# Optimization experiments

Hardware: AMD Instinct MI355X
Metric: run time of the kernel (lower is better)

Reference implementation:

```python
import math
import jax
import jax.numpy as jnp
from jax import lax

D_MODEL = 1024
BATCH = 8
SEQ = 2048
DEPTH = 1
DEC_BATCH = 128
DEC_SEQ = 8

RW_HEAD = 64
RW_HEADS = D_MODEL // 128
RW_DIM = RW_HEADS * RW_HEAD
RW_DECAY_LORA = 64
RW_A_LORA = 64
RW_GATE_LORA = 128
RW_LN_EPS = 64e-5
RW_COLS = 3 * RW_DIM + RW_DECAY_LORA + RW_A_LORA + RW_GATE_LORA
SSM_DIM = D_MODEL
SSM_HEAD = 64
SSM_HEADS = SSM_DIM // SSM_HEAD
SSM_GROUPS = 2
SSM_STATE = 128
SSM_CONV = 4
SSM_CHUNK = 128
SSM_CONV_DIM = SSM_DIM + 2 * SSM_GROUPS * SSM_STATE
SSM_COLS = SSM_DIM + SSM_CONV_DIM + SSM_HEADS
GATE_COLS = 2 * D_MODEL
IN_COLS = RW_COLS + SSM_COLS + GATE_COLS
PEER_HEADS = 8
PEER_NKEYS = 128
PEER_EXPERTS = PEER_NKEYS * PEER_NKEYS
PEER_TOPK = 16
PEER_DKEY = 256
PEER_BLOCK = 128
NORM_EPS = 1e-6


def _rmsnorm(x, g):
    xf = x.astype(jnp.float32)
    y = xf * lax.rsqrt(jnp.mean(xf * xf, axis=-1, keepdims=True) + NORM_EPS)
    return (y * g.astype(jnp.float32)).astype(x.dtype)


def _seg_decay(a):
    L = a.shape[-1]
    cs = jnp.cumsum(a, axis=-1)
    seg = cs[..., :, None] - cs[..., None, :]
    mask = jnp.tril(jnp.ones((L, L), dtype=bool))
    return jnp.exp(jnp.where(mask, seg, -jnp.inf))


def _rwkv7(p, p_prev, s0, mu, w0, w2, a0, a2, g2, k_k, k_a, r_k, ln_w, ln_b):
    f32 = jnp.float32
    B, T, _ = p.shape
    prev = jnp.concatenate([p_prev[:, None], p[:, :-1]], axis=1)
    q = p + (prev - p) * mu
    o = 0
    r = q[..., o:o + RW_DIM]; o += RW_DIM
    k = q[..., o:o + RW_DIM]; o += RW_DIM
    v = q[..., o:o + RW_DIM]; o += RW_DIM
    lw = q[..., o:o + RW_DECAY_LORA]; o += RW_DECAY_LORA
    la = q[..., o:o + RW_A_LORA]; o += RW_A_LORA
    lg = q[..., o:o + RW_GATE_LORA]
    w = -jax.nn.softplus(-(w0 + jnp.tanh(lw) @ w2).astype(f32)) - 0.5
    decay = jnp.exp(-jnp.exp(w))
    a = jax.nn.sigmoid((a0 + la @ a2).astype(f32))
    g = (jax.nn.sigmoid(lg) @ g2).astype(f32)
    hs = lambda t: t.reshape(B, T, RW_HEADS, RW_HEAD).astype(f32)
    r, k, v, decay, a = hs(r), hs(k), hs(v), hs(decay), hs(a)
    kk = k * k_k.reshape(RW_HEADS, RW_HEAD).astype(f32)
    kk = kk / jnp.maximum(jnp.sqrt(jnp.sum(kk * kk, axis=-1, keepdims=True)), 1e-12)
    k = k * (1.0 + (a - 1.0) * k_a.reshape(RW_HEADS, RW_HEAD).astype(f32))

    def step(S, inp):
        r_t, d_t, k_t, v_t, kk_t, b_t = inp
        sk = jnp.einsum('bhvk,bhk->bhv', S, kk_t)
        S = S * d_t[:, :, None, :] - sk[..., None] * b_t[:, :, None, :] + v_t[..., None] * k_t[:, :, None, :]
        return S, jnp.einsum('bhvk,bhk->bhv', S, r_t)

    tm = lambda t: jnp.moveaxis(t, 1, 0)
    sT, y = lax.scan(step, s0.astype(f32), (tm(r), tm(decay), tm(k), tm(v), tm(kk), tm(kk * a)))
    y = jnp.moveaxis(y, 0, 1)
    mean = jnp.mean(y, axis=-1, keepdims=True)
    var = jnp.mean(jnp.square(y - mean), axis=-1, keepdims=True)
    yn = ((y - mean) * lax.rsqrt(var + RW_LN_EPS)).reshape(B, T, RW_DIM)
    yn = yn * ln_w.astype(f32) + ln_b.astype(f32)
    bonus = (jnp.sum(r * k * r_k.astype(f32), axis=-1, keepdims=True) * v).reshape(B, T, RW_DIM)
    out = ((yn + bonus) * g).astype(p.dtype)
    return out, sT.astype(s0.dtype)


def _ssd(X, dA, Bm, Cm, h0):
    Bsz, T, H, P = X.shape
    G, N = Bm.shape[2], Bm.shape[3]
    J = H // G
    L = math.gcd(T, SSM_CHUNK)
    nc = T // L
    X = X.reshape(Bsz, nc, L, G, J, P)
    a = jnp.transpose(dA.reshape(Bsz, nc, L, G, J), (0, 3, 4, 1, 2))
    Bc = Bm.reshape(Bsz, nc, L, G, N)
    Cc = Cm.reshape(Bsz, nc, L, G, N)
    cs = jnp.cumsum(a, axis=-1)
    cb = jnp.einsum('bclgn,bcsgn->bgcls', Cc, Bc)
    y_diag = jnp.einsum('bgcls,bgjcls,bcsgjp->bclgjp', cb, _seg_decay(a), X)
    decay_states = jnp.exp(cs[..., -1:] - cs)
    states = jnp.einsum('bclgn,bgjcl,bclgjp->bcgjpn', Bc, decay_states, X)
    states = jnp.concatenate([h0.reshape(Bsz, 1, G, J, P, N), states], axis=1)
    chunk_a = jnp.pad(cs[..., -1], ((0, 0), (0, 0), (0, 0), (1, 0)))
    new_states = jnp.einsum('bgjzc,bcgjpn->bzgjpn', _seg_decay(chunk_a), states)
    y_off = jnp.einsum('bclgn,bcgjpn,bgjcl->bclgjp', Cc, new_states[:, :-1], jnp.exp(cs))
    y = (y_diag + y_off).reshape(Bsz, T, H, P)
    return y, new_states[:, -1].reshape(Bsz, H, P, N)


def _mamba2(p, conv_buf, h0, conv_w, conv_b, dt_bias, A_log, D_skip, norm_w):
    f32 = jnp.float32
    B, T, _ = p.shape
    z = p[..., :SSM_DIM]
    xbc = p[..., SSM_DIM:SSM_DIM + SSM_CONV_DIM]
    dt = p[..., SSM_DIM + SSM_CONV_DIM:]
    full = jnp.concatenate([conv_buf.astype(p.dtype), xbc], axis=1)
    new_buf = full[:, -(SSM_CONV - 1):]
    conv = conv_b + full[:, 0:T] * conv_w[0]
    for j in range(1, SSM_CONV):
        conv = conv + full[:, j:j + T] * conv_w[j]
    xbc = jax.nn.silu(conv)
    gn = SSM_GROUPS * SSM_STATE
    xs = xbc[..., :SSM_DIM].reshape(B, T, SSM_HEADS, SSM_HEAD).astype(f32)
    Bm = xbc[..., SSM_DIM:SSM_DIM + gn].reshape(B, T, SSM_GROUPS, SSM_STATE).astype(f32)
    Cm = xbc[..., SSM_DIM + gn:].reshape(B, T, SSM_GROUPS, SSM_STATE).astype(f32)
    dt = jax.nn.softplus((dt + dt_bias).astype(f32))
    A = -jnp.exp(A_log.astype(f32))
    y, hT = _ssd(xs * dt[..., None], dt * A, Bm, Cm, h0.astype(f32))
    y = y + xs * D_skip.astype(f32)[:, None]
    y = y.reshape(B, T, SSM_DIM) * jax.nn.silu(z.astype(f32))
    yg = y.reshape(B, T, SSM_GROUPS, SSM_DIM // SSM_GROUPS)
    yg = yg * lax.rsqrt(jnp.mean(yg * yg, axis=-1, keepdims=True) + NORM_EPS)
    out = (yg.reshape(B, T, SSM_DIM) * norm_w.astype(f32)).astype(p.dtype)
    return out, new_buf.astype(conv_buf.dtype), hT.astype(h0.dtype)


def _peer(xn, wq, keys, u, v):
    B, T, D = xn.shape
    n = B * T
    n_pad = -(-n // PEER_BLOCK) * PEER_BLOCK
    xt = jnp.pad(xn.reshape(n, D), ((0, n_pad - n), (0, 0))).reshape(n_pad // PEER_BLOCK, PEER_BLOCK, D)

    def block(xb):
        q = (xb @ wq).reshape(PEER_BLOCK, PEER_HEADS, 2, PEER_DKEY // 2)
        s = jnp.einsum('thpd,hpkd->thpk', q, keys).astype(jnp.float32)
        s1, i1 = lax.top_k(s[:, :, 0], PEER_TOPK)
        s2, i2 = lax.top_k(s[:, :, 1], PEER_TOPK)
        cand = (s1[..., :, None] + s2[..., None, :]).reshape(PEER_BLOCK, PEER_HEADS, PEER_TOPK * PEER_TOPK)
        sc, ic = lax.top_k(cand, PEER_TOPK)
        e1 = jnp.take_along_axis(i1, ic // PEER_TOPK, axis=-1)
        e2 = jnp.take_along_axis(i2, ic % PEER_TOPK, axis=-1)
        idx = e1 * PEER_NKEYS + e2
        gate = jax.nn.softmax(sc, axis=-1)
        act = jax.nn.gelu(jnp.einsum('td,thkd->thk', xb, u[idx]).astype(jnp.float32), approximate=False)
        return jnp.einsum('thk,thkd->td', (gate * act).astype(xb.dtype), v[idx])

    out = lax.map(block, xt)
    return out.reshape(n_pad, D)[:n].reshape(B, T, D)


def _layer(x, c, shift0, wkv0, conv0, ssm0, lp):
    f32 = jnp.float32
    mod = jax.nn.silu(c) @ lp['w_ada'] + lp['b_ada']
    sh1, sc1, gt1, sh2, sc2, gt2 = jnp.split(mod, 6, axis=-1)
    xn = _rmsnorm(x, lp['norm1_g']) * (1 + sc1[:, None]) + sh1[:, None]
    proj = xn @ lp['w_in']
    p_rw = proj[..., :RW_COLS]
    p_ssm = proj[..., RW_COLS:RW_COLS + SSM_COLS]
    p_gate = proj[..., RW_COLS + SSM_COLS:]
    p_prev = shift0.astype(x.dtype) @ lp['w_in'][:, :RW_COLS]
    o_a, wkvT = _rwkv7(p_rw, p_prev, wkv0, lp['rw_mu'], lp['rw_w0'], lp['rw_w2'], lp['rw_a0'], lp['rw_a2'],
                       lp['rw_g2'], lp['rw_k_k'], lp['rw_k_a'], lp['rw_r_k'], lp['rw_ln_w'], lp['rw_ln_b'])
    o_b, convT, ssmT = _mamba2(p_ssm, conv0, ssm0, lp['ssm_conv_w'], lp['ssm_conv_b'], lp['ssm_dt_bias'],
                               lp['ssm_A_log'], lp['ssm_D'], lp['ssm_norm_w'])
    g = jax.nn.sigmoid(p_gate.astype(f32)).astype(x.dtype)
    merged = g[..., :D_MODEL] * (o_a @ lp['w_pa']) + g[..., D_MODEL:] * (o_b @ lp['w_pb'])
    x = x + gt1[:, None] * (merged @ lp['w_out'])
    xn2 = _rmsnorm(x, lp['norm2_g']) * (1 + sc2[:, None]) + sh2[:, None]
    x = x + gt2[:, None] * _peer(xn2, lp['peer_wq'], lp['peer_keys'], lp['peer_u'], lp['peer_v'])
    return x, xn[:, -1].astype(shift0.dtype), wkvT, convT, ssmT


def _trunk(x, c, shift, wkv, conv, ssm, params, final_g, w_ada_f, b_ada_f):
    n_sh, n_wkv, n_conv, n_ssm = [], [], [], []
    for l in range(DEPTH):
        lp = {name: arr[l] for name, arr in params.items()}
        x, s_sh, s_wkv, s_conv, s_ssm = _layer(x, c, shift[l], wkv[l], conv[l], ssm[l], lp)
        n_sh.append(s_sh); n_wkv.append(s_wkv); n_conv.append(s_conv); n_ssm.append(s_ssm)
    fm = jax.nn.silu(c) @ w_ada_f + b_ada_f
    shf, scf = jnp.split(fm, 2, axis=-1)
    y = _rmsnorm(x, final_g) * (1 + scf[:, None]) + shf[:, None]
    return y, jnp.stack(n_sh), jnp.stack(n_wkv), jnp.stack(n_conv), jnp.stack(n_ssm)


def setup_inputs(seed: int = 0) -> dict:
    key = jax.random.key(seed)
    ks = iter(jax.random.split(key, 48))
    f32 = jnp.float32
    nrm = lambda shape, scale: jax.random.normal(next(ks), shape, f32) * scale
    uni = lambda shape, lo, hi: jax.random.uniform(next(ks), shape, f32, lo, hi)
    L = DEPTH
    dt0 = jnp.exp(uni((L, SSM_HEADS), math.log(1e-3), math.log(1e-1)))
    return {
# ... rest of the reference not shown
```

## Files before the change

kernel.hip:

```cpp
#include <hip/hip_runtime.h>
#include <hip/hip_cooperative_groups.h>
#include <cstdio>
namespace cg = cooperative_groups;

#ifndef MEGA
#define MEGA 1
#endif

typedef unsigned short u16;
typedef __attribute__((ext_vector_type(8))) short bf16x8;
typedef __attribute__((ext_vector_type(4))) float f32x4;

__device__ __forceinline__ int opaque_tid() { int t = threadIdx.x; asm volatile("" : "+v"(t)); return t; }
#define TIDX opaque_tid()

constexpr int D = 1024;
constexpr int NP = 16384, NS = 1024, NT = NP + NS, NSEQ = 136;
constexpr int NROWS = NT + 128;
constexpr int PCOLS = 4368;
constexpr int INCOLS = 6416;
constexpr int C_LW = 1536, C_LA = 1600, C_LG = 1664, C_Z = 1792, C_XBC = 2816, C_DT = 4352;
constexpr int G_A = 4368, G_B = 5392;
constexpr size_t O_Y = 0, O_PSHIFT = 17825792, O_PWKV = 17833984, O_PCONV = 18096128, O_PSSM = 18132992,
                 O_SSHIFT = 19181568, O_SWKV = 19312640, O_SCONV = 23506944, O_SSSM = 24096768;
// ... 60 lines not shown
  return x;
}

__device__ __forceinline__ const float* xrow(const P& p, int n) {
  return n < NP ? p.x_prompt + (size_t)n * D : p.x_sample + (size_t)(n - NP) * D;
}
__device__ __forceinline__ void tok2seq(int n, int& seq, int& t, int& T) {
  if (n < NP) { seq = n >> 11; t = n & 2047; T = 2048; }
  else { int m = n - NP; seq = 8 + (m >> 3); t = m & 7; T = 8; }
}
__device__ __forceinline__ float* seq_out(float* out, int seq, size_t op, size_t os, size_t per) {
  return seq < 8 ? out + op + (size_t)seq * per : out + os + (size_t)(seq - 8) * per;
}

constexpr int LROW = 144;
template <bool DEEP = true>
__device__ __forceinline__ void gemm_tile(const u16* __restrict__ A, int lda, int m0, const u16* __restrict__ Bt,
                                          int ldb, int n0, int K, f32x4 (&acc)[4][4], char* smem) {
  char* sA = smem;
  char* sB = smem + 128 * LROW;
  const int tid = TIDX, lane = tid & 63, wid = tid >> 6, wr = wid >> 1, wc = wid & 1, fr = lane & 15,
            fq = lane >> 4;
  uint4 ra0, ra1, ra2, ra3, rb0, rb1, rb2, rb3;
  uint4 sa0, sa1, sa2, sa3, sb0, sb1, sb2, sb3;
  const int nk = K / 64;
  const int lrow = tid >> 3, lch = tid & 7;
  const u16* gA = A + (size_t)(m0 + lrow) * lda + lch * 8;
  const u16* gB = Bt + (size_t)(n0 + lrow) * ldb + lch * 8;
#define GLOAD(x0, x1, x2, x3, y0, y1, y2, y3, kt)                   \
  {                                                                 \
    x0 = *(const uint4*)(gA + (kt) * 64);                           \
    x1 = *(const uint4*)(gA + (size_t)32 * lda + (kt) * 64);        \
    x2 = *(const uint4*)(gA + (size_t)64 * lda + (kt) * 64);        \
    x3 = *(const uint4*)(gA + (size_t)96 * lda + (kt) * 64);        \
    y0 = *(const uint4*)(gB + (kt) * 64);                           \
    y1 = *(const uint4*)(gB + (size_t)32 * ldb + (kt) * 64);        \
    y2 = *(const uint4*)(gB + (size_t)64 * ldb + (kt) * 64);        \
    y3 = *(const uint4*)(gB + (size_t)96 * ldb + (kt) * 64);        \
  }
#define LSTORE(x0, x1, x2, x3, y0, y1, y2, y3)                      \
  {                                                                 \
    char* wa = sA + lrow * LROW + lch * 16;                         \
    char* wb = sB + lrow * LROW + lch * 16;                         \
    *(uint4*)(wa) = x0; *(uint4*)(wa + 32 * LROW) = x1; *(uint4*)(wa + 64 * LROW) = x2; *(uint4*)(wa + 96 * LROW) = x3; \
    *(uint4*)(wb) = y0; *(uint4*)(wb + 32 * LROW) = y1; *(uint4*)(wb + 64 * LROW) = y2; *(uint4*)(wb + 96 * LROW) = y3; \
  }
#define COMPUTE_TILE()                                                                                                   \
  {                                                                                                                      \
    _Pragma("unroll") for (int s = 0; s < 2; s++) {                                                                      \
      bf16x8 af[4], bfr[4];                                                                                              \
      _Pragma("unroll") for (int m = 0; m < 4; m++) af[m] = *(const bf16x8*)(sA + (wr * 64 + m * 16 + fr) * LROW + s * 64 + fq * 16); \
      _Pragma("unroll") for (int n = 0; n < 4; n++) bfr[n] = *(const bf16x8*)(sB + (wc * 64 + n * 16 + fr) * LROW + s * 64 + fq * 16); \
      _Pragma("unroll") for (int m = 0; m < 4; m++)                                                                      \
        _Pragma("unroll") for (int n = 0; n < 4; n++) acc[m][n] = __builtin_amdgcn_mfma_f32_16x16x32_bf16(af[m], bfr[n], acc[m][n], 0, 0, 0); \
    }                                                                                                                    \
  }
  GLOAD(ra0, ra1, ra2, ra3, rb0, rb1, rb2, rb3, 0);
  if constexpr (DEEP) {
    GLOAD(sa0, sa1, sa2, sa3, sb0, sb1, sb2, sb3, 1);
#pragma unroll 1
    for (int kt = 0; kt < nk; kt += 2) {
      __syncthreads();
      LSTORE(ra0, ra1, ra2, ra3, rb0, rb1, rb2, rb3);
      __syncthreads();
      if (kt + 2 < nk) GLOAD(ra0, ra1, ra2, ra3, rb0, rb1, rb2, rb3, kt + 2);
      COMPUTE_TILE();
      __syncthreads();
      LSTORE(sa0, sa1, sa2, sa3, sb0, sb1, sb2, sb3);
      __syncthreads();
      if (kt + 3 < nk) GLOAD(sa0, sa1, sa2, sa3, sb0, sb1, sb2, sb3, kt + 3);
      COMPUTE_TILE();
    }
  } else {
#pragma unroll 1
    for (int kt = 0; kt < nk; kt++) {
      __syncthreads();
      LSTORE(ra0, ra1, ra2, ra3, rb0, rb1, rb2, rb3);
      __syncthreads();
      if (kt + 1 < nk) GLOAD(ra0, ra1, ra2, ra3, rb0, rb1, rb2, rb3, kt + 1);
      COMPUTE_TILE();
    }
  }
  __syncthreads();
}
__device__ __forceinline__ void zero_acc(f32x4 (&acc)[4][4]) {
#pragma unroll
  for (int m = 0; m < 4; m++)
#pragma unroll
    for (int n = 0; n < 4; n++) acc[m][n] = f32x4{0.f, 0.f, 0.f, 0.f};
}
#define ACC_FOREACH(...)                                                                    \
  {                                                                                         \
    const int _l = TIDX & 63, _w = TIDX >> 6, _wr = _w >> 1, _wc = _w & 1;    \
    const int _fr = _l & 15, _fq = _l >> 4;                                                 \
    _Pragma("unroll") for (int m = 0; m < 4; m++) _Pragma("unroll") for (int n = 0; n < 4; n++) \
        _Pragma("unroll") for (int j = 0; j < 4; j++) {                                     \
      const int row = _wr * 64 + m * 16 + _fq * 4 + j, col = _wc * 64 + n * 16 + _fr;       \
      __VA_ARGS__                                                                           \
    }                                                                                       \
  }

struct TileIter {
  int x, lb, nbx, tpx, total, MT, NT, r;
  __device__ __forceinline__ TileIter(int bid, int nb, int MT_, int NT_) : MT(MT_), NT(NT_), r(0) {
    total = MT * NT; x = bid & 7; lb = bid >> 3; nbx = nb >> 3; tpx = (total + 7) >> 3;
  }
  __device__ __forceinline__ bool next(int& mt, int& nt) {
    const int idx = lb + r * nbx;
    r++;
    if (idx >= tpx) return false;
    const int lin = x * tpx + idx;
    if (lin >= total) return false;
    const int bsz = 8 * NT, band = lin / bsz, rem = lin - band * bsz;
    const int mb = min(8, MT - band * 8);
    nt = rem / mb; mt = band * 8 + (rem - nt * mb);
    return true;
  }
};

__device__ void transpose_tile(const float* __restrict__ src, int K, int N, u16* __restrict__ dst, int tile,
                               char* smem) {
  const int ntn = (N + 63) / 64, kt = tile / ntn, nt = tile % ntn, tid = TIDX;
  float(*s)[65] = (float(*)[65])smem;
  __syncthreads();
#pragma unroll 4
  for (int i = 0; i < 16; i++) {
    int r = (tid >> 6) + 4 * i, n = nt * 64 + (tid & 63);
    s[r][tid & 63] = (n < N) ? src[(size_t)(kt * 64 + r) * N + n] : 0.f;
  }
  __syncthreads();
#pragma unroll 4
  for (int i = 0; i < 8; i++) {
    int nl = (tid >> 5) + 8 * i, n = nt * 64 + nl, kl = (tid & 31) * 2;
    if (n < N) *(unsigned*)(dst + (size_t)n * K + kt * 64 + kl) = pack2(s[kl][nl], s[kl + 1][nl]);
  }
}

__device__ void mod_item(const P& p, int item2, char* smem) {
  const int item = item2 >> 1, kh2 = item2 & 1;
  const int tid = TIDX, j = tid & 31, g = tid >> 5;
  const int col0 = item * 32;
  const float* W; const float* bias; int N, cw;
  if (col0 < 6144) { W = p.w_ada; bias = p.b_ada; N = 6144; cw = col0; }
  else { W = p.w_ada_f; bias = p.b_ada_f; N = 2048; cw = col0 - 6144; }
  float(*cs)[68] = (float(*)[68])smem;
  float acc[17];
#pragma unroll
  for (int s = 0; s < 17; s++) acc[s] = 0.f;
  for (int k0 = kh2 * 512; k0 < kh2 * 512 + 512; k0 += 64) {
    __syncthreads();
    {
      float cv[34];
#pragma unroll
      for (int i = 0; i < 34; i++) {
        const int idx = tid + i * 256, seq = idx >> 6, kk = idx & 63;
        cv[i] = seq < 8 ? p.c_prompt[seq * 1024 + k0 + kk] : p.c_sample[(seq - 8) * 1024 + k0 + kk];
      }
#pragma unroll
      for (int i = 0; i < 34; i++) {
        const int idx = tid + i * 256;
        cs[idx >> 6][idx & 63] = siluf_(cv[i]);
      }
    }
    __syncthreads();
#pragma unroll 1
    for (int kh = 0; kh < 2; kh++) {
// ... 20 lines not shown
constexpr int J_LORA = 8 + 8 + 16;
constexpr int PH0_ITEMS = J_MOD + J_WIN + J_WPA + J_WPB + J_WOUT + J_WQ + J_LORA + J_KEYS + J_SHIFT;

__device__ void phase0(const P& p, int bid, int nb, char* smem) {
  for (int it = bid; it < PH0_ITEMS; it += nb) {
    int i = it;
    if (i < J_MOD) { mod_item(p, i, smem); continue; }
    i -= J_MOD;
    if (i < J_WIN) { transpose_tile(p.w_in, 1024, INCOLS, p.w_inT, i, smem); continue; }
    i -= J_WIN;
    if (i < J_WPA) { transpose_tile(p.w_pa, 512, 1024, p.w_paT, i, smem); continue; }
    i -= J_WPA;
    if (i < J_WPB) { transpose_tile(p.w_pb, 1024, 1024, p.w_pbT, i, smem); continue; }
    i -= J_WPB;
    if (i < J_WOUT) { transpose_tile(p.w_out, 1024, 1024, p.w_outT, i, smem); continue; }
    i -= J_WOUT;
    if (i < J_WQ) { transpose_tile(p.peer_wq, 1024, 2048, p.wqT, i, smem); continue; }
    i -= J_WQ;
    if (i < 8) { transpose_tile(p.rw_w2, 64, 512, p.w2T, i, smem); continue; }
    if (i < 16) { transpose_tile(p.rw_a2, 64, 512, p.a2T, i - 8, smem); continue; }
    if (i < 32) { transpose_tile(p.rw_g2, 128, 512, p.g2T, i - 16, smem); continue; }
    i -= J_LORA;
    const float* src; u16* dst;
    if (i < J_KEYS) { src = p.peer_keys + (size_t)i * 2048; dst = p.keysb + (size_t)i * 2048; }
    else { i -= J_KEYS; src = p.state_shift + (size_t)i * 2048; dst = p.xn + (size_t)NT * D + (size_t)i * 2048; }
    const float4* s4 = (const float4*)src + TIDX * 2;
    float4 a = s4[0], b = s4[1];
    uint4 o; o.x = pack2(a.x, a.y); o.y = pack2(a.z, a.w); o.z = pack2(b.x, b.y); o.w = pack2(b.z, b.w);
    *((uint4*)dst + TIDX) = o;
  }
}

template <bool SECOND>
__device__ void phase_norm(const P& p, int bid, int nb) {
  const int lane = TIDX & 63, wid = TIDX >> 6;
  const float* gam = SECOND ? p.norm2_g : p.norm1_g;
  for (int it = bid; it < NT / 8; it += nb) {
    const int nA = it * 8 + wid * 2;
    float4 v[2][4];
#pragma unroll
    for (int k = 0; k < 2; k++) {
      const int n = nA + k;
      const float* xr = SECOND ? p.out + O_Y + (size_t)n * D : xrow(p, n);
#pragma unroll
      for (int i = 0; i < 4; i++) v[k][i] = ((const float4*)xr)[lane + 64 * i];
    }
#pragma unroll
    for (int k = 0; k < 2; k++) {
      const int n = nA + k;
      int seq, t, T; tok2seq(n, seq, t, T);
      const float* md = p.mod + (size_t)seq * 8192 + (SECOND ? 3072 : 0);
      float ss = 0.f;
#pragma unroll
      for (int i = 0; i < 4; i++)
        ss += v[k][i].x * v[k][i].x + v[k][i].y * v[k][i].y + v[k][i].z * v[k][i].z + v[k][i].w * v[k][i].w;
      ss = wave_sum(ss);
      const float rstd = rsqrtf(ss * (1.f / 1024.f) + 1e-6f);
      const bool last = (!SECOND) && (t == T - 1);
      float* so = seq_out(p.out, seq, O_PSHIFT, O_SSHIFT, 1024);
#pragma unroll
      for (int i = 0; i < 4; i++) {
        const int c = (lane + 64 * i) * 4;
        const float4 g = *(const float4*)(gam + c), sh = *(const float4*)(md + c), sc = *(const float4*)(md + 1024 + c);
        float4 o;
        o.x = v[k][i].x * rstd * g.x * (1.f + sc.x) + sh.x;
        o.y = v[k][i].y * rstd * g.y * (1.f + sc.y) + sh.y;
        o.z = v[k][i].z * rstd * g.z * (1.f + sc.z) + sh.z;
        o.w = v[k][i].w * rstd * g.w * (1.f + sc.w) + sh.w;
        uint2 pk; pk.x = pack2(o.x, o.y); pk.y = pack2(o.z, o.w);
        *(uint2*)(p.xn + (size_t)n * D + c) = pk;
        if (last) *(float4*)(so + c) = o;
      }
    }
  }
}

constexpr int P2_NT = 35, P2_MT = 137;
__device__ void phase2(const P& p, int bid, int nb, char* smem) {
  TileIter ti(bid, nb, P2_MT, P2_NT);
  int mt, nt;
  while (ti.next(mt, nt)) {
    f32x4 acc[4][4];
    zero_acc(acc);
    gemm_tile(p.xn, D, mt * 128, p.w_inT, D, nt * 128, D, acc, smem);
    ACC_FOREACH({
      const int gc = nt * 128 + col;
      if (gc < PCOLS) p.proj[(size_t)(mt * 128 + row) * PCOLS + gc] = f2bf(acc[m][n][j]);
    })
  }
}

__device__ void rwkv_lerp_item(const P& p, int item) {
  const int tid = TIDX;
  const int n0 = item * 8;
  int seq, t0, T; tok2seq(n0, seq, t0, T);
  uint4 pcv[7], ppv[7];
#pragma unroll
  for (int i = 0; i < 7; i++) {
    const int idx = tid + i * 256, tok = idx / 224, c = (idx % 224) * 8;
    const int n = n0 + tok, t = t0 + tok;
    pcv[i] = *(const uint4*)(p.proj + (size_t)n * PCOLS + c);
    const size_t prow = t > 0 ? (size_t)(n - 1) : (size_t)(NT + (seq >= 8 ? seq - 8 : 0));
    ppv[i] = *(const uint4*)(p.proj + prow * PCOLS + c);
    if (t == 0 && seq < 8) ppv[i] = make_uint4(0, 0, 0, 0);
  }
#pragma unroll
  for (int i = 0; i < 7; i++) {
    const int idx = tid + i * 256, tok = idx / 224, c = (idx % 224) * 8;
    const int n = n0 + tok;
    const float4 mu0 = *(const float4*)(p.rw_mu + c), mu1 = *(const float4*)(p.rw_mu + c + 4);
    const float mus[8] = {mu0.x, mu0.y, mu0.z, mu0.w, mu1.x, mu1.y, mu1.z, mu1.w};
    const unsigned pcs[4] = {pcv[i].x, pcv[i].y, pcv[i].z, pcv[i].w}, pps[4] = {ppv[i].x, ppv[i].y, ppv[i].z, ppv[i].w};
    unsigned o[4];
#pragma unroll
    for (int e = 0; e < 4; e++) {
      float a0 = bflo(pcs[e]), a1 = bfhi(pcs[e]), b0 = bflo(pps[e]), b1 = bfhi(pps[e]);
      float q0 = a0 + (b0 - a0) * mus[2 * e], q1 = a1 + (b1 - a1) * mus[2 * e + 1];
      if (c >= C_LW && c < C_LA) { q0 = tanhf(q0); q1 = tanhf(q1); }
      else if (c >= C_LG) { q0 = sigmoidf_(q0); q1 = sigmoidf_(q1); }
      o[e] = pack2(q0, q1);
    }
    u16* dst;
    if (c < 512) dst = p.prep + (size_t)n * 3584 + 512 + c;
    else if (c < 1024) dst = p.prep + (size_t)n * 3584 + 1024 + (c - 512);
    else if (c < 1536) dst = p.prep + (size_t)n * 3584 + 2560 + (c - 1024);
    else dst = p.lora + (size_t)n * 256 + (c - 1536);
    *(uint4*)dst = make_uint4(o[0], o[1], o[2], o[3]);
  }
}

__device__ void rwkv_lora_item(const P& p, int mt, int nt, char* smem) {
  const int tid = TIDX, lane = tid & 63, wid = tid >> 6, wr = wid >> 1, wc = wid & 1, fr = lane & 15, fq = lane >> 4;
  const int col0 = nt * 128;
  f32x4 acc[4][4];
  zero_acc(acc);
  gemm_tile<false>(p.lora, 256, mt * 128, p.w2T, 64, col0, 64, acc, smem);
  ACC_FOREACH({
    const int gc = col0 + col;
    const float wpre = p.rw_w0[gc] + acc[m][n][j];
    const float w = -softplusf_(-wpre) - 0.5f;
    p.prep[(size_t)(mt * 128 + row) * 3584 + gc] = f2bf(-expf(w));
  })
  zero_acc(acc);
  gemm_tile<false>(p.lora + 128, 256, mt * 128, p.g2T, 128, col0, 128, acc, smem);
  ACC_FOREACH({ p.prep[(size_t)(mt * 128 + row) * 3584 + 3072 + col0 + col] = f2bf(acc[m][n][j]); })
  zero_acc(acc);
  gemm_tile<false>(p.lora + 64, 256, mt * 128, p.a2T, 64, col0, 64, acc, smem);
  float a0c[4], kkc[4], kac[4];
#pragma unroll
  for (int n = 0; n < 4; n++) {
    const int gc = col0 + wc * 64 + n * 16 + fr;
    a0c[n] = p.rw_a0[gc]; kkc[n] = p.rw_k_k[gc]; kac[n] = p.rw_k_a[gc];
  }
#pragma unroll
  for (int m = 0; m < 4; m++)
#pragma unroll
    for (int j = 0; j < 4; j++) {
      const int row = mt * 128 + wr * 64 + m * 16 + fq * 4 + j;
      u16* pr = p.prep + (size_t)row * 3584 + col0 + wc * 64 + fr;
      float kx[4], kkv[4], av[4];
      float ss = 0.f;
#pragma unroll
      for (int n = 0; n < 4; n++) {
        kx[n] = bf2f(pr[1024 + n * 16]);
        av[n] = sigmoidf_(a0c[n] + acc[m][n][j]);
        kkv[n] = kx[n] * kkc[n];
        ss += kkv[n] * kkv[n];
      }
      ss = allreduce16(ss);
      const float inv = 1.f / fmaxf(sqrtf(ss), 1e-12f);
#pragma unroll
      for (int n = 0; n < 4; n++) {
        const float kk = kkv[n] * inv;
        pr[1024 + n * 16] = f2bf(kx[n] * (1.f + (av[n] - 1.f) * kac[n]));
        pr[1536 + n * 16] = f2bf(kk);
        pr[2048 + n * 16] = f2bf(kk * av[n]);
      }
    }
}

__device__ void conv_prep_item(const P& p, int item) {
  const int tid = TIDX;
  const int n0 = item * 8;
  int seq, t0, T; tok2seq(n0, seq, t0, T);
  if (tid < 192) {
    const int c = tid * 8;
    uint4 rows[11];
#pragma unroll
    for (int j = 0; j < 11; j++) {
      const int tt = t0 - 3 + j;
      rows[j] = make_uint4(0, 0, 0, 0);
      if (tt >= 0) rows[j] = *(const uint4*)(p.proj + (size_t)(n0 - 3 + j) * PCOLS + C_XBC + c);
      else if (seq >= 8) {
        const float* sc = p.state_conv + ((size_t)(seq - 8) * 3 + (tt + 3)) * 1536 + c;
        const float4 a = *(const float4*)sc, b = *(const float4*)(sc + 4);
        rows[j] = make_uint4(pack2(a.x, a.y), pack2(a.z, a.w), pack2(b.x, b.y), pack2(b.z, b.w));
      }
    }
    float w[4][8], cb[8];
#pragma unroll
    for (int j = 0; j < 4; j++) {
      const float4 a = *(const float4*)(p.conv_w + j * 1536 + c), b = *(const float4*)(p.conv_w + j * 1536 + c + 4);
      w[j][0] = a.x; w[j][1] = a.y; w[j][2] = a.z; w[j][3] = a.w; w[j][4] = b.x; w[j][5] = b.y; w[j][6] = b.z; w[j][7] = b.w;
    }
    {
      const float4 a = *(const float4*)(p.conv_b + c), b = *(const float4*)(p.conv_b + c + 4);
      cb[0] = a.x; cb[1] = a.y; cb[2] = a.z; cb[3] = a.w; cb[4] = b.x; cb[5] = b.y; cb[6] = b.z; cb[7] = b.w;
    }
#pragma unroll
    for (int k = 0; k < 8; k++) {
      float o[8];
#pragma unroll
      for (int e = 0; e < 8; e++) o[e] = cb[e];
#pragma unroll
      for (int j = 0; j < 4; j++) {
        const uint4 r = rows[k + j];
        const unsigned rs[4] = {r.x, r.y, r.z, r.w};
#pragma unroll
        for (int e = 0; e < 4; e++) { o[2 * e] += bflo(rs[e]) * w[j][2 * e]; o[2 * e + 1] += bfhi(rs[e]) * w[j][2 * e + 1]; }
      }
      *(uint4*)(p.xc + (size_t)(n0 + k) * 1536 + c) =
          make_uint4(pack2(siluf_(o[0]), siluf_(o[1])), pack2(siluf_(o[2]), siluf_(o[3])), pack2(siluf_(o[4]), siluf_(o[5])),
                     pack2(siluf_(o[6]), siluf_(o[7])));
    }
    if (t0 + 8 == T) {
      float* co = seq_out(p.out, seq, O_PCONV, O_SCONV, 3 * 1536);
#pragma unroll
      for (int j = 0; j < 3; j++) {
        const uint4 r = rows[8 + j];
        *(float4*)(co + j * 1536 + c) = make_float4(bflo(r.x), bfhi(r.x), bflo(r.y), bfhi(r.y));
// ... 352 lines not shown
    if (i < P4_RS) rwkv_scan_item(p, 8 + (i >> 5), (i >> 2) & 7, i & 3, smem);
    else { i -= P4_RS; ssm_scan_item(p, 8 + (i >> 5), (i >> 1) & 15, i & 1, smem); }
  }
}

__device__ void phase5(const P& p, int bid, int nb) {
  const int lane = TIDX & 63, wid = TIDX >> 6;
  for (int it = bid; it < NT / 4; it += nb) {
    const int n = it * 4 + wid;
    const uint4 sy0 = *(const uint4*)(p.proj + (size_t)n * PCOLS + C_XBC + lane * 16);
    const uint4 sy1 = *(const uint4*)(p.proj + (size_t)n * PCOLS + C_XBC + lane * 16 + 8);
    const uint4 sz0 = *(const uint4*)(p.proj + (size_t)n * PCOLS + C_Z + lane * 16);
    const uint4 sz1 = *(const uint4*)(p.proj + (size_t)n * PCOLS + C_Z + lane * 16 + 8);
    {
      const int c = lane * 8;
      uint4 yu = *(const uint4*)(p.proj + (size_t)n * PCOLS + c);
      const u16* pr = p.prep + (size_t)n * 3584 + c;
      uint4 ru = *(const uint4*)(pr + 512), ku = *(const uint4*)(pr + 1024), vu = *(const uint4*)(pr + 2560),
            gu = *(const uint4*)(pr + 3072);
      unsigned ys[4] = {yu.x, yu.y, yu.z, yu.w}, rs[4] = {ru.x, ru.y, ru.z, ru.w}, ks_[4] = {ku.x, ku.y, ku.z, ku.w},
               vs[4] = {vu.x, vu.y, vu.z, vu.w}, gs[4] = {gu.x, gu.y, gu.z, gu.w};
      float y[8], r[8], k[8], v[8], g[8];
#pragma unroll
      for (int e = 0; e < 4; e++) {
        y[2 * e] = bflo(ys[e]); y[2 * e + 1] = bfhi(ys[e]);
        r[2 * e] = bflo(rs[e]); r[2 * e + 1] = bfhi(rs[e]);
        k[2 * e] = bflo(ks_[e]); k[2 * e + 1] = bfhi(ks_[e]);
        v[2 * e] = bflo(vs[e]); v[2 * e + 1] = bfhi(vs[e]);
        g[2 * e] = bflo(gs[e]); g[2 * e + 1] = bfhi(gs[e]);
      }
      float s = 0.f, bn = 0.f;
#pragma unroll
      for (int e = 0; e < 8; e++) { s += y[e]; bn += r[e] * k[e] * p.rw_r_k[c + e]; }
      s = allreduce8(s); bn = allreduce8(bn);
      const float mean = s * (1.f / 64.f);
      float vr = 0.f;
#pragma unroll
      for (int e = 0; e < 8; e++) { const float d = y[e] - mean; vr += d * d; }
      vr = allreduce8(vr) * (1.f / 64.f);
      const float rs_ = rsqrtf(vr + 64e-5f);
      float o[8];
#pragma unroll
      for (int e = 0; e < 8; e++) {
        const float yn = (y[e] - mean) * rs_ * p.rw_ln_w[c + e] + p.rw_ln_b[c + e];
        o[e] = (yn + bn * v[e]) * g[e];
      }
      uint4 ou; ou.x = pack2(o[0], o[1]); ou.y = pack2(o[2], o[3]); ou.z = pack2(o[4], o[5]); ou.w = pack2(o[6], o[7]);
      *(uint4*)(p.oa + (size_t)n * 512 + c) = ou;
    }
    {
      const int c = lane * 16;
      float yv[16];
      float ss = 0.f;
#pragma unroll
      for (int hh = 0; hh < 2; hh++) {
        const uint4 yu = hh ? sy1 : sy0;
        const uint4 zu = hh ? sz1 : sz0;
        unsigned ys[4] = {yu.x, yu.y, yu.z, yu.w}, zs[4] = {zu.x, zu.y, zu.z, zu.w};
#pragma unroll
        for (int e = 0; e < 4; e++) {
          const float a = bflo(ys[e]) * siluf_(bflo(zs[e])), b = bfhi(ys[e]) * siluf_(bfhi(zs[e]));
          yv[hh * 8 + 2 * e] = a; yv[hh * 8 + 2 * e + 1] = b;
          ss += a * a + b * b;
        }
      }
#pragma unroll
      for (int o = 16; o >= 1; o >>= 1) ss += __shfl_xor(ss, o, 64);
      const float rstd = rsqrtf(ss * (1.f / 512.f) + 1e-6f);
      unsigned ou[8];
#pragma unroll
      for (int e = 0; e < 8; e++)
        ou[e] = pack2(yv[2 * e] * rstd * p.ssm_norm_w[c + 2 * e], yv[2 * e + 1] * rstd * p.ssm_norm_w[c + 2 * e + 1]);
      *(uint4*)(p.ob + (size_t)n * 1024 + c) = make_uint4(ou[0], ou[1], ou[2], ou[3]);
      *(uint4*)(p.ob + (size_t)n * 1024 + c + 8) = make_uint4(ou[4], ou[5], ou[6], ou[7]);
    }
  }
}

__device__ void phase6(const P& p, int bid, int nb, char* smem) {
  TileIter ti(bid, nb, 136, 8);
  int mt, nt;
  while (ti.next(mt, nt)) {
    f32x4 ac[4][4];
    u16* Lm = (u16*)(smem + 2 * 128 * LROW);
    zero_acc(ac);
    gemm_tile(p.xn, D, mt * 128, p.w_inT + (size_t)G_A * D, D, nt * 128, D, ac, smem);
    ACC_FOREACH({ Lm[row * 136 + col] = f2bf(sigmoidf_(ac[m][n][j])); })
    zero_acc(ac);
    gemm_tile(p.oa, 512, mt * 128, p.w_paT, 512, nt * 128, 512, ac, smem);
    ACC_FOREACH({ Lm[row * 136 + col] = f2bf(bf2f(Lm[row * 136 + col]) * ac[m][n][j]); })
    zero_acc(ac);
    gemm_tile(p.xn, D, mt * 128, p.w_inT + (size_t)G_B * D, D, nt * 128, D, ac, smem);
    ACC_FOREACH({ p.merged[(size_t)(mt * 128 + row) * D + nt * 128 + col] = f2bf(sigmoidf_(ac[m][n][j])); })
    zero_acc(ac);
    gemm_tile(p.ob, D, mt * 128, p.w_pbT, D, nt * 128, D, ac, smem);
    ACC_FOREACH({
      u16* mp = p.merged + (size_t)(mt * 128 + row) * D + nt * 128 + col;
      *mp = f2bf(bf2f(Lm[row * 136 + col]) + bf2f(*mp) * ac[m][n][j]);
    })
  }
}

constexpr int P7_G = 136 * 8, P7_CV = 16384;
constexpr float U_SCALE = 256.f, V_SCALE = 32.f;
__device__ void phase7(const P& p, int bid, int nb, char* smem) {
  {
    TileIter ti(bid, nb, 136, 8);
    int mt, nt;
    while (ti.next(mt, nt)) {
      f32x4 acc[4][4];
      zero_acc(acc);
      gemm_tile(p.merged, D, mt * 128, p.w_outT, D, nt * 128, D, acc, smem);
      ACC_FOREACH({
        const int nn = mt * 128 + row, c = nt * 128 + col;
        int seq, t, T; tok2seq(nn, seq, t, T);
        const float gt = p.mod[(size_t)seq * 8192 + 2048 + c];
        p.out[O_Y + (size_t)nn * D + c] = xrow(p, nn)[c] + gt * acc[m][n][j];
      })
    }
  }
  for (int it0 = bid; it0 < P7_CV; it0 += 4 * nb) {
    const int tid = TIDX;
    float4 va[4], vb[4];
#pragma unroll
    for (int r = 0; r < 4; r++) {
      const int it = it0 + r * nb;
      if (it < P7_CV) {
        const float* src = it < 8192 ? p.peer_u + (size_t)it * 2048 : p.peer_v + (size_t)(it - 8192) * 2048;
        const float4* s4 = (const float4*)src + tid * 2;
        va[r] = s4[0]; vb[r] = s4[1];
      }
    }
#pragma unroll
    for (int r = 0; r < 4; r++) {
      const int it = it0 + r * nb;
      if (it < P7_CV) {
        unsigned char* dst = it < 8192 ? (unsigned char*)p.ub + (size_t)it * 2048 : (unsigned char*)p.vb + (size_t)(it - 8192) * 2048;
        const float sc = it < 8192 ? U_SCALE : V_SCALE;
        const float4 a = va[r], b = vb[r];
        int lo = __builtin_amdgcn_cvt_pk_fp8_f32(a.x * sc, a.y * sc, 0, false);
        lo = __builtin_amdgcn_cvt_pk_fp8_f32(a.z * sc, a.w * sc, lo, true);
        int hi = __builtin_amdgcn_cvt_pk_fp8_f32(b.x * sc, b.y * sc, 0, false);
        hi = __builtin_amdgcn_cvt_pk_fp8_f32(b.z * sc, b.w * sc, hi, true);
        *((uint2*)dst + tid) = make_uint2((unsigned)lo, (unsigned)hi);
      }
    }
  }
}

__device__ void phase9(const P& p, int bid, int nb, char* smem) {
  const int tid = TIDX, lane = tid & 63, wid = tid >> 6, wr = wid >> 1, wc = wid & 1, fr = lane & 15,
            fq = lane >> 4;
  TileIter ti(bid, nb, 136, 16);
  int mt, nt;
  while (ti.next(mt, nt)) {
    f32x4 acc[4][4];
    zero_acc(acc);
    gemm_tile<false>(p.xn, D, mt * 128, p.wqT, D, nt * 128, D, acc, smem);
    u16* Lq = (u16*)smem;
    ACC_FOREACH({ Lq[row * 136 + col] = f2bf(acc[m][n][j]); })
    __syncthreads();
    f32x4 sc[4][4];
    zero_acc(sc);
    const u16* kb = p.keysb + (size_t)nt * 128 * 128;
#pragma unroll 1
    for (int s = 0; s < 4; s++) {
      bf16x8 af[4], bfr[4];
#pragma unroll
      for (int m = 0; m < 4; m++) af[m] = *(const bf16x8*)((const char*)Lq + (wr * 64 + m * 16 + fr) * 272 + s * 64 + fq * 16);
#pragma unroll
      for (int n = 0; n < 4; n++) bfr[n] = *(const bf16x8*)(kb + (size_t)(wc * 64 + n * 16 + fr) * 128 + s * 32 + fq * 8);
#pragma unroll
      for (int m = 0; m < 4; m++)
#pragma unroll
        for (int n = 0; n < 4; n++) sc[m][n] = __builtin_amdgcn_mfma_f32_16x16x32_bf16(af[m], bfr[n], sc[m][n], 0, 0, 0);
    }
    __syncthreads();
    float* Ls = (float*)smem;
#pragma unroll
    for (int m = 0; m < 4; m++)
#pragma unroll
      for (int n = 0; n < 4; n++)
#pragma unroll
        for (int j = 0; j < 4; j++) Ls[(wr * 64 + m * 16 + fq * 4 + j) * 129 + wc * 64 + n * 16 + fr] = sc[m][n][j];
    __syncthreads();
    {
      const int row = tid >> 1, half = tid & 1;
      float* Lr = Ls + row * 129;
      const size_t ob = ((size_t)(mt * 128 + row) * 16 + nt) * 16;
      for (int r = 0; r < 16; r++) {
        float best = -INFINITY; int bi = 0;
        for (int i = 0; i < 64; i++) {
          const float v = Lr[half + 2 * i];
          if (v > best) { best = v; bi = half + 2 * i; }
        }
        const float ov = __shfl_xor(best, 1, 64);
        const int oi = __shfl_xor(bi, 1, 64);
        if (ov > best || (ov == best && oi < bi)) { best = ov; bi = oi; }
        if ((bi & 1) == half) Lr[bi] = -INFINITY;
        if (half == 0) { p.topv[ob + r] = best; p.topi[ob + r] = bi; }
      }
    }
    __syncthreads();
  }
}

__device__ __forceinline__ void cand_ij(int lane, int& ci, int& cj) {
  int i = 0, rem = lane;
#pragma unroll
  for (int r = 0; r < 16; r++) {
    const int cnt = 16 / (r + 1);
    if (i == r && rem >= cnt) { rem -= cnt; i = r + 1; }
  }
  ci = i; cj = rem;
}

typedef __attribute__((ext_vector_type(2))) __bf16 bf2_t;
__device__ __forceinline__ float dot2bf(unsigned a, unsigned b, float c) {
  return __builtin_amdgcn_fdot2_f32_bf16(__builtin_bit_cast(bf2_t, a), __builtin_bit_cast(bf2_t, b), c, false);
}
template <int CTRL, int RM>
__device__ __forceinline__ float dppf_m(float x) {
  return __int_as_float(__builtin_amdgcn_update_dpp(0, __float_as_int(x), CTRL, RM, 0xf, false));
}
__device__ __forceinline__ float wave_sum_l63(float x) {
  x += dppf<0xB1>(x);
  x += dppf<0x4E>(x);
  x += dppf<0x141>(x);
  x += dppf<0x140>(x);
  x += dppf_m<0x142, 0xA>(x);
  x += dppf_m<0x143, 0xC>(x);
  return x;
}
__device__ __forceinline__ float readlane_f(float x, int l) {
  return __int_as_float(__builtin_amdgcn_readlane(__float_as_int(x), l));
}
__device__ __forceinline__ void axpy8(float* acc, float w, uint4 v) {
  acc[0] += w * bflo(v.x); acc[1] += w * bfhi(v.x); acc[2] += w * bflo(v.y); acc[3] += w * bfhi(v.y);
  acc[4] += w * bflo(v.z); acc[5] += w * bfhi(v.z); acc[6] += w * bflo(v.w); acc[7] += w * bfhi(v.w);
}

// ... 294 lines not shown
```

Baseline: 2.285 ms.

## Use direct global-to-LDS loads with double buffering for all GEMM tiles

```diff
diff --git a/kernel.hip b/kernel.hip
--- a/kernel.hip
+++ b/kernel.hip
@@ -166,6 +166,54 @@
     }
   }
   __syncthreads();
+}
+#define GL_RAW_BARRIER() { asm volatile("s_waitcnt vmcnt(0)" ::: "memory"); asm volatile("s_waitcnt lgkmcnt(0)" ::: "memory"); __builtin_amdgcn_s_barrier(); }
+__device__ __forceinline__ void gemm_tile_glds(const u16* __restrict__ A, int lda, int m0, const u16* __restrict__ Bt,
+                                               int ldb, int n0, int K, f32x4 (&acc)[4][4], char* smem) {
+  const int tid = TIDX, lane = tid & 63, wid = tid >> 6, wr = wid >> 1, wc = wid & 1, fr = lane & 15, fq = lane >> 4;
+  const int nk = K / 64;
+  const int srow = tid >> 3, sc = (tid & 7) ^ ((srow >> 1) & 7);
+  const u16* gA = A + (size_t)(m0 + srow) * lda + sc * 8;
+  const u16* gB = Bt + (size_t)(n0 + srow) * ldb + sc * 8;
+  char* const lbase = smem + tid * 16;
+  const int swz = (fr >> 1) & 7;
+  const int aoff = (wr * 64 + fr) * 128, boff = 16384 + (wc * 64 + fr) * 128;
+#define GL_STAGE(buf, kt)                                                                                         \
+  {                                                                                                               \
+    _Pragma("unroll") for (int i = 0; i < 4; i++) {                                                               \
+      __builtin_amdgcn_global_load_lds((const unsigned*)(gA + (size_t)(32 * i) * lda + (kt) * 64),               \
+                                       (unsigned*)(lbase + (buf) * 32768 + i * 4096), 16, 0, 0);                  \
+      __builtin_amdgcn_global_load_lds((const unsigned*)(gB + (size_t)(32 * i) * ldb + (kt) * 64),               \
+                                       (unsigned*)(lbase + (buf) * 32768 + 16384 + i * 4096), 16, 0, 0);          \
+    }                                                                                                             \
+  }
+#define GL_COMPUTE(buf)                                                                                           \
+  {                                                                                                               \
+    const char* pb = smem + (buf) * 32768;                                                                        \
+    _Pragma("unroll") for (int s = 0; s < 2; s++) {                                                               \
+      bf16x8 af[4], bfr[4];                                                                                       \
+      const int so = ((s * 4 + fq) ^ swz) * 16;                                                                   \
+      _Pragma("unroll") for (int m = 0; m < 4; m++) af[m] = *(const bf16x8*)(pb + aoff + m * 2048 + so);          \
+      _Pragma("unroll") for (int n = 0; n < 4; n++) bfr[n] = *(const bf16x8*)(pb + boff + n * 2048 + so);         \
+      _Pragma("unroll") for (int m = 0; m < 4; m++)                                                               \
+        _Pragma("unroll") for (int n = 0; n < 4; n++)                                                             \
+          acc[m][n] = __builtin_amdgcn_mfma_f32_16x16x32_bf16(af[m], bfr[n], acc[m][n], 0, 0, 0);                 \
+    }                                                                                                             \
+  }
+  __syncthreads();
+  GL_STAGE(0, 0)
+  GL_RAW_BARRIER()
+#pragma unroll 1
+  for (int kt = 0; kt < nk; kt += 2) {
+    if (kt + 1 < nk) GL_STAGE(1, kt + 1)
+    GL_COMPUTE(0)
+    GL_RAW_BARRIER()
+    if (kt + 1 < nk) {
+      if (kt + 2 < nk) GL_STAGE(0, kt + 2)
+      GL_COMPUTE(1)
+      GL_RAW_BARRIER()
+    }
+  }
 }
 __device__ __forceinline__ void zero_acc(f32x4 (&acc)[4][4]) {
 #pragma unroll
@@ -352,7 +400,7 @@
   while (ti.next(mt, nt)) {
     f32x4 acc[4][4];
     zero_acc(acc);
-    gemm_tile(p.xn, D, mt * 128, p.w_inT, D, nt * 128, D, acc, smem);
+    gemm_tile_glds(p.xn, D, mt * 128, p.w_inT, D, nt * 128, D, acc, smem);
     ACC_FOREACH({
       const int gc = nt * 128 + col;
       if (gc < PCOLS) p.proj[(size_t)(mt * 128 + row) * PCOLS + gc] = f2bf(acc[m][n][j]);
@@ -404,7 +452,7 @@
   const int col0 = nt * 128;
   f32x4 acc[4][4];
   zero_acc(acc);
-  gemm_tile<false>(p.lora, 256, mt * 128, p.w2T, 64, col0, 64, acc, smem);
+  gemm_tile_glds(p.lora, 256, mt * 128, p.w2T, 64, col0, 64, acc, smem);
   ACC_FOREACH({
     const int gc = col0 + col;
     const float wpre = p.rw_w0[gc] + acc[m][n][j];
@@ -412,10 +460,10 @@
     p.prep[(size_t)(mt * 128 + row) * 3584 + gc] = f2bf(-expf(w));
   })
   zero_acc(acc);
-  gemm_tile<false>(p.lora + 128, 256, mt * 128, p.g2T, 128, col0, 128, acc, smem);
+  gemm_tile_glds(p.lora + 128, 256, mt * 128, p.g2T, 128, col0, 128, acc, smem);
   ACC_FOREACH({ p.prep[(size_t)(mt * 128 + row) * 3584 + 3072 + col0 + col] = f2bf(acc[m][n][j]); })
   zero_acc(acc);
-  gemm_tile<false>(p.lora + 64, 256, mt * 128, p.a2T, 64, col0, 64, acc, smem);
+  gemm_tile_glds(p.lora + 64, 256, mt * 128, p.a2T, 64, col0, 64, acc, smem);
   float a0c[4], kkc[4], kac[4];
 #pragma unroll
   for (int n = 0; n < 4; n++) {
@@ -934,21 +982,30 @@
   int mt, nt;
   while (ti.next(mt, nt)) {
     f32x4 ac[4][4];
-    u16* Lm = (u16*)(smem + 2 * 128 * LROW);
+    u16* mrow = p.merged + (size_t)mt * 128 * D + nt * 128;
     zero_acc(ac);
-    gemm_tile(p.xn, D, mt * 128, p.w_inT + (size_t)G_A * D, D, nt * 128, D, ac, smem);
-    ACC_FOREACH({ Lm[row * 136 + col] = f2bf(sigmoidf_(ac[m][n][j])); })
+    gemm_tile_glds(p.xn, D, mt * 128, p.w_inT + (size_t)G_A * D, D, nt * 128, D, ac, smem);
+    ACC_FOREACH({ mrow[(size_t)row * D + col] = f2bf(sigmoidf_(ac[m][n][j])); })
     zero_acc(ac);
-    gemm_tile(p.oa, 512, mt * 128, p.w_paT, 512, nt * 128, 512, ac, smem);
-    ACC_FOREACH({ Lm[row * 136 + col] = f2bf(bf2f(Lm[row * 136 + col]) * ac[m][n][j]); })
+    gemm_tile_glds(p.oa, 512, mt * 128, p.w_paT, 512, nt * 128, 512, ac, smem);
+    ACC_FOREACH({ u16* mp = mrow + (size_t)row * D + col; *mp = f2bf(bf2f(*mp) * ac[m][n][j]); })
     zero_acc(ac);
-    gemm_tile(p.xn, D, mt * 128, p.w_inT + (size_t)G_B * D, D, nt * 128, D, ac, smem);
-    ACC_FOREACH({ p.merged[(size_t)(mt * 128 + row) * D + nt * 128 + col] = f2bf(sigmoidf_(ac[m][n][j])); })
+    gemm_tile_glds(p.xn, D, mt * 128, p.w_inT + (size_t)G_B * D, D, nt * 128, D, ac, smem);
+    unsigned sg[4][4][2];
+#pragma unroll
+    for (int m = 0; m < 4; m++)
+#pragma unroll
+      for (int n = 0; n < 4; n++) {
+        sg[m][n][0] = pack2(sigmoidf_(ac[m][n][0]), sigmoidf_(ac[m][n][1]));
+        sg[m][n][1] = pack2(sigmoidf_(ac[m][n][2]), sigmoidf_(ac[m][n][3]));
+      }
     zero_acc(ac);
-    gemm_tile(p.ob, D, mt * 128, p.w_pbT, D, nt * 128, D, ac, smem);
+    gemm_tile_glds(p.ob, D, mt * 128, p.w_pbT, D, nt * 128, D, ac, smem);
     ACC_FOREACH({
-      u16* mp = p.merged + (size_t)(mt * 128 + row) * D + nt * 128 + col;
-      *mp = f2bf(bf2f(Lm[row * 136 + col]) + bf2f(*mp) * ac[m][n][j]);
+      const unsigned gu = sg[m][n][j >> 1];
+      const float gv = (j & 1) ? bfhi(gu) : bflo(gu);
+      u16* mp = mrow + (size_t)row * D + col;
+      *mp = f2bf(bf2f(*mp) + gv * ac[m][n][j]);
     })
   }
 }
@@ -962,7 +1019,7 @@
     while (ti.next(mt, nt)) {
       f32x4 acc[4][4];
       zero_acc(acc);
-      gemm_tile(p.merged, D, mt * 128, p.w_outT, D, nt * 128, D, acc, smem);
+      gemm_tile_glds(p.merged, D, mt * 128, p.w_outT, D, nt * 128, D, acc, smem);
       ACC_FOREACH({
         const int nn = mt * 128 + row, c = nt * 128 + col;
         int seq, t, T; tok2seq(nn, seq, t, T);
@@ -1008,7 +1065,7 @@
   while (ti.next(mt, nt)) {
     f32x4 acc[4][4];
     zero_acc(acc);
-    gemm_tile<false>(p.xn, D, mt * 128, p.wqT, D, nt * 128, D, acc, smem);
+    gemm_tile_glds(p.xn, D, mt * 128, p.wqT, D, nt * 128, D, acc, smem);
     u16* Lq = (u16*)smem;
     ACC_FOREACH({ Lq[row * 136 + col] = f2bf(acc[m][n][j]); })
     __syncthreads();
```

New measurement: 2.253 ms. About the same (-1.4%).
